# Kernel tuning notes

Hardware: AMD Instinct MI355X
Metric: run time of the kernel (lower is better)

## Reference

```python
import jax, jax.numpy as jnp
from jax import lax

D_MODEL = 2048
BATCH = 2
SEQ = 4096
DEPTH = 4

N_MIXERS = 4
N_HEADS = 16
HEAD_DIM = D_MODEL // N_HEADS
MLA_HEADS = 16
MLA_Q_LORA = 512
MLA_KV_LORA = 512
MLA_NOPE = 128
MLA_ROPE = 64
MLA_V = 128
ROPE_THETA = 10000.0
HGRN_EXPAND = 128
HGRN_HEADS = D_MODEL // HGRN_EXPAND
HGRN_KDIM = HGRN_EXPAND
HGRN_VDIM = D_MODEL // HGRN_HEADS
HGRN_CHUNK = 64
Q_BLOCK = 128
MOBA_BLOCK = 256
MOBA_TOPK = 3
MOBA_Q_CHUNK = 16
D_FF = 4 * D_MODEL
ALPHA = float((2 * DEPTH) ** 0.25)
BETA = float((8 * DEPTH) ** -0.25)
LN_EPS = 1e-5
RMS_EPS = 1e-6
N_MLA_LAYERS = len(range(0, DEPTH, N_MIXERS))
N_HGRN_LAYERS = len(range(1, DEPTH, N_MIXERS))
N_SB_LAYERS = len(range(2, DEPTH, N_MIXERS))
N_MOBA_LAYERS = len(range(3, DEPTH, N_MIXERS))


F32 = jnp.float32


def layer_norm(x, g, b):
    xf = x.astype(F32)
    mu = jnp.mean(xf, axis=-1, keepdims=True)
    var = jnp.mean(jnp.square(xf - mu), axis=-1, keepdims=True)
    y = (xf - mu) * lax.rsqrt(var + LN_EPS) * g.astype(F32) + b.astype(F32)
    return y.astype(x.dtype)


def rms_norm(x, g):
    xf = x.astype(F32)
    y = xf * lax.rsqrt(jnp.mean(jnp.square(xf), axis=-1, keepdims=True) + RMS_EPS) * g.astype(F32)
    return y.astype(x.dtype)


def rope_cos_sin(S):
    inv = 1.0 / (ROPE_THETA ** (jnp.arange(0, MLA_ROPE, 2, dtype=F32) / MLA_ROPE))
    ang = jnp.arange(S, dtype=F32)[:, None] * inv[None, :]
    return jnp.cos(ang), jnp.sin(ang)


def apply_rope(x, cos, sin):
    x1, x2 = x[..., : MLA_ROPE // 2], x[..., MLA_ROPE // 2:]
    y = jnp.concatenate([x1 * cos - x2 * sin, x2 * cos + x1 * sin], axis=-1)
    return y.astype(x.dtype)


def causal_softmax_attention(q, k, v, scale):
    B, H, S, dk = q.shape
    nq = S // Q_BLOCK
    qb = q.reshape(B, H, nq, Q_BLOCK, dk).transpose(2, 0, 1, 3, 4)
    key_pos = jnp.arange(S)

    def one_block(args):
        q_blk, i = args
        s = jnp.einsum('bhqd,bhkd->bhqk', q_blk, k).astype(F32) * scale
        q_pos = i * Q_BLOCK + jnp.arange(Q_BLOCK)
        s = jnp.where(key_pos[None, :] <= q_pos[:, None], s, -jnp.inf)
        p = jax.nn.softmax(s, axis=-1).astype(v.dtype)
        return jnp.einsum('bhqk,bhkd->bhqd', p, v)

    o = lax.map(one_block, (qb, jnp.arange(nq)))
    return o.transpose(1, 0, 3, 2, 4).reshape(B, S, H, v.shape[-1])


def mla_mixer(x, w_in, q_norm, kv_norm, w_uq, w_ukv, w_o):
    B, S, _ = x.shape
    h = x @ w_in
    cq = h[..., :MLA_Q_LORA]
    ckv = h[..., MLA_Q_LORA:MLA_Q_LORA + MLA_KV_LORA]
    k_rope = h[..., MLA_Q_LORA + MLA_KV_LORA:]
    cq = rms_norm(cq, q_norm)
    ckv = rms_norm(ckv, kv_norm)
    q = (cq @ w_uq).reshape(B, S, MLA_HEADS, MLA_NOPE + MLA_ROPE)
    kv = (ckv @ w_ukv).reshape(B, S, MLA_HEADS, MLA_NOPE + MLA_V)
    q_nope, q_rope = q[..., :MLA_NOPE], q[..., MLA_NOPE:]
    k_nope, v = kv[..., :MLA_NOPE], kv[..., MLA_NOPE:]
    cos, sin = rope_cos_sin(S)
    q_rope = apply_rope(q_rope, cos[:, None, :], sin[:, None, :])
    k_rope = apply_rope(k_rope, cos, sin)
    k_rope = jnp.broadcast_to(k_rope[:, :, None, :], (B, S, MLA_HEADS, MLA_ROPE))
    q = jnp.concatenate([q_nope, q_rope], axis=-1).transpose(0, 2, 1, 3)
    k = jnp.concatenate([k_nope, k_rope], axis=-1).transpose(0, 2, 1, 3)
    v = v.transpose(0, 2, 1, 3)
    o = causal_softmax_attention(q, k, v, (MLA_NOPE + MLA_ROPE) ** -0.5)
    return o.reshape(B, S, MLA_HEADS * MLA_V) @ w_o


def hgrn2_mixer(x, w_in, lb, o_norm, w_o):
    B, S, D = x.shape
    q, f_pre, i_in, g = jnp.split(x @ w_in, 4, axis=-1)
    lb = lb.astype(F32)
    log_f = jnp.logaddexp(jnp.log(lb), jnp.log1p(-lb) + jax.nn.log_sigmoid(f_pre.astype(F32)))
    k = -jnp.expm1(log_f)
    n = S // HGRN_CHUNK

    def chunks(t, dh):
        return t.astype(F32).reshape(B, n, HGRN_CHUNK, HGRN_HEADS, dh).transpose(1, 0, 3, 2, 4)

    xs = (chunks(q, HGRN_KDIM), chunks(k, HGRN_KDIM), chunks(i_in, HGRN_VDIM), chunks(log_f, HGRN_KDIM))
    causal = jnp.tril(jnp.ones((HGRN_CHUNK, HGRN_CHUNK), dtype=bool))

    def step(state, inp):
        qc, kc, vc, lf = inp
        b = jnp.cumsum(lf, axis=2)
        diff = b[:, :, :, None, :] - b[:, :, None, :, :]
        decay = jnp.exp(jnp.where(causal[:, :, None], diff, -jnp.inf))
        a = jnp.sum(qc[:, :, :, None, :] * kc[:, :, None, :, :] * decay, axis=-1)
        o = (jnp.einsum('bhts,bhsv->bhtv', a, vc)
             + jnp.einsum('bhtd,bhdv->bhtv', qc * jnp.exp(b), state))
        b_end = b[:, :, -1, :]
        state = (jnp.exp(b_end)[..., None] * state
                 + jnp.einsum('bhsd,bhsv->bhdv', kc * jnp.exp(b_end[:, :, None, :] - b), vc))
        return state, o

    state0 = jnp.zeros((B, HGRN_HEADS, HGRN_KDIM, HGRN_VDIM), F32)
    _, o = lax.scan(step, state0, xs)
    o = o.transpose(1, 0, 3, 2, 4).reshape(B, S, HGRN_HEADS, HGRN_VDIM)
    o = rms_norm(o, o_norm.reshape(HGRN_HEADS, HGRN_VDIM))
    o = o.reshape(B, S, D).astype(x.dtype) * jax.nn.silu(g)
    return o @ w_o


def stick_breaking_attention(q, k, v):
    B, H, S, d = q.shape
    scale = d ** -0.5
    nq = S // Q_BLOCK
    qb = q.reshape(B, H, nq, Q_BLOCK, d).transpose(2, 0, 1, 3, 4)
    key_pos = jnp.arange(S)

    def one_block(args):
        q_blk, i = args
        z = jnp.einsum('bhqd,bhkd->bhqk', q_blk, k).astype(F32) * scale
        q_pos = i * Q_BLOCK + jnp.arange(Q_BLOCK)
        strict = key_pos[None, :] < q_pos[:, None]
        log_1m = jnp.where(strict, jax.nn.log_sigmoid(-z), 0.0)
        after = lax.cumsum(log_1m, axis=3, reverse=True) - log_1m
        w = jnp.where(strict, jnp.exp(jax.nn.log_sigmoid(z) + after), 0.0).astype(v.dtype)
        return jnp.einsum('bhqk,bhkd->bhqd', w, v)

    o = lax.map(one_block, (qb, jnp.arange(nq)))
    return o.transpose(1, 0, 3, 2, 4).reshape(B, S, H, d)


def stick_breaking_mixer(x, w_in, w_o):
    B, S, D = x.shape
    q, k, v = jnp.split(x @ w_in, 3, axis=-1)
    heads = lambda t: t.reshape(B, S, N_HEADS, HEAD_DIM).transpose(0, 2, 1, 3)
    o = stick_breaking_attention(heads(q), heads(k), heads(v))
    return o.reshape(B, S, D) @ w_o


def moba_attention(q, k, v):
    B, H, S, d = q.shape
    s_pad = -(-S // MOBA_BLOCK) * MOBA_BLOCK
    pad = ((0, 0), (0, 0), (0, s_pad - S), (0, 0))
    q, k, v = jnp.pad(q, pad), jnp.pad(k, pad), jnp.pad(v, pad)
    nb = s_pad // MOBA_BLOCK
    k_sel = min(MOBA_TOPK, nb)
    scale = d ** -0.5
    k_blocks = k.reshape(B, H, nb, MOBA_BLOCK, d)
    v_blocks = v.reshape(B, H, nb, MOBA_BLOCK, d)
    k_mean = jnp.mean(k_blocks.astype(F32), axis=3)
    gate = jnp.einsum('bhsd,bhnd->bhsn', q.astype(F32), k_mean)
    q_blk = jnp.arange(s_pad) // MOBA_BLOCK
    fully_past = jnp.arange(nb)[None, :] < q_blk[:, None]
    gate = jnp.where(fully_past, gate, -jnp.inf)
    _, sel = lax.top_k(gate, k_sel)
    n_chunks = s_pad // MOBA_Q_CHUNK
    q_c = q.reshape(B, H, n_chunks, MOBA_Q_CHUNK, d).transpose(2, 0, 1, 3, 4)
    sel_c = sel.reshape(B, H, n_chunks, MOBA_Q_CHUNK, k_sel).transpose(2, 0, 1, 3, 4)
    b_idx = jnp.arange(B)[:, None, None, None]
    h_idx = jnp.arange(H)[None, :, None, None]
    n_g = k_sel * MOBA_BLOCK

    def one_chunk(args):
        qb, sb, ci = args
        start = ci * MOBA_Q_CHUNK
        blk = start // MOBA_BLOCK
        q_pos = start + jnp.arange(MOBA_Q_CHUNK)
        k_g = k_blocks[b_idx, h_idx, sb]
        v_g = v_blocks[b_idx, h_idx, sb]
        s_g = jnp.einsum('bhqd,bhqrkd->bhqrk', qb, k_g).astype(F32) * scale
        valid = jnp.arange(k_sel) < blk
        s_g = jnp.where(valid[None, None, None, :, None], s_g, -jnp.inf)
        k_own = lax.dynamic_slice_in_dim(k, blk * MOBA_BLOCK, MOBA_BLOCK, axis=2)
        v_own = lax.dynamic_slice_in_dim(v, blk * MOBA_BLOCK, MOBA_BLOCK, axis=2)
        s_own = jnp.einsum('bhqd,bhkd->bhqk', qb, k_own).astype(F32) * scale
        own_pos = blk * MOBA_BLOCK + jnp.arange(MOBA_BLOCK)
        s_own = jnp.where(own_pos[None, :] <= q_pos[:, None], s_own, -jnp.inf)
        logits = jnp.concatenate([s_g.reshape(B, H, MOBA_Q_CHUNK, n_g), s_own], axis=-1)
        p = jax.nn.softmax(logits, axis=-1).astype(v.dtype)
        p_g = p[..., :n_g].reshape(B, H, MOBA_Q_CHUNK, k_sel, MOBA_BLOCK)
        return (jnp.einsum('bhqrk,bhqrkd->bhqd', p_g, v_g)
                + jnp.einsum('bhqk,bhkd->bhqd', p[..., n_g:], v_own))

    o = lax.map(one_chunk, (q_c, sel_c, jnp.arange(n_chunks)))
    o = o.transpose(1, 0, 3, 2, 4).reshape(B, s_pad, H, d)
    return o[:, :S]


def moba_mixer(x, w_in, w_o):
    B, S, D = x.shape
    q, k, v = jnp.split(x @ w_in, 3, axis=-1)
    heads = lambda t: t.reshape(B, S, N_HEADS, HEAD_DIM).transpose(0, 2, 1, 3)
    o = moba_attention(heads(q), heads(k), heads(v))
    return o.reshape(B, S, D) @ w_o


def sq_relu_mlp(x, w1, w2):
    return jnp.square(jax.nn.relu(x @ w1)) @ w2


def setup_inputs(seed: int = 0) -> dict:
    key = jax.random.key(seed)
    ks = jax.random.split(key, 20)

    def dense(k, shape, fan_in, scale=1.0):
        return jax.random.normal(k, shape, F32) * (scale * fan_in ** -0.5)

    def gain(k, shape):
        return 1.0 + 0.05 * jax.random.normal(k, shape, F32)

    D = D_MODEL
    mla_in_w = MLA_Q_LORA + MLA_KV_LORA + MLA_ROPE
    return {
        "x": jax.random.normal(ks[0], (BATCH, SEQ, D), F32),
        "mla_w_in": dense(ks[1], (N_MLA_LAYERS, D, mla_in_w), D),
        "mla_q_norm": gain(ks[2], (N_MLA_LAYERS, MLA_Q_LORA)),
        "mla_kv_norm": gain(ks[3], (N_MLA_LAYERS, MLA_KV_LORA)),
        "mla_w_uq": dense(ks[4], (N_MLA_LAYERS, MLA_Q_LORA, MLA_HEADS * (MLA_NOPE + MLA_ROPE)), MLA_Q_LORA),
        "mla_w_ukv": dense(ks[5], (N_MLA_LAYERS, MLA_KV_LORA, MLA_HEADS * (MLA_NOPE + MLA_V)), MLA_KV_LORA),
        "mla_w_o": dense(ks[6], (N_MLA_LAYERS, MLA_HEADS * MLA_V, D), MLA_HEADS * MLA_V, BETA),
        "hgrn_w_in": dense(ks[7], (N_HGRN_LAYERS, D, 4 * D), D),
        "hgrn_lb_logits": 0.1 * jax.random.normal(ks[8], (DEPTH, D), F32),
        "hgrn_o_norm": gain(ks[9], (N_HGRN_LAYERS, D)),
        "hgrn_w_o": dense(ks[10], (N_HGRN_LAYERS, D, D), D, BETA),
        "sb_w_in": dense(ks[11], (N_SB_LAYERS, D, 3 * D), D),
        "sb_w_o": dense(ks[12], (N_SB_LAYERS, D, D), D, BETA),
        "moba_w_in": dense(ks[13], (N_MOBA_LAYERS, D, 3 * D), D),
        "moba_w_o": dense(ks[14], (N_MOBA_LAYERS, D, D), D, BETA),
# ... rest of the reference not shown
```

## Files before the change

### kernel.hip

```cpp
#include <hip/hip_runtime.h>
#include <hip/hip_cooperative_groups.h>
#include <cstdio>
#include <cstdint>
namespace cg = cooperative_groups;

namespace pg8 {
#define PG8_LAS __attribute__((address_space(3)))
typedef unsigned short bf16_t;
typedef short bf16x8 __attribute__((ext_vector_type(8)));
typedef float f32x4 __attribute__((ext_vector_type(4)));
typedef unsigned u32x4 __attribute__((ext_vector_type(4)));
constexpr int BM = 256, BK = 64, HALF = 128, HTB = HALF * BK * 2  , STAGE_BYTES = 8 * HTB, NXCD = 8, WGM = 8;

__host__ __device__ __forceinline__ int lds_byte(int r, int c) { const int st = (r >> 4) * 2 + (c >> 5), rr = r & 15, cc = c & 31, ob = rr * 64 + cc * 2; return st * 1024 + (ob ^ (((ob >> 9) & 1) << 5)); }
__host__ __device__ __forceinline__ void stage_rc(int b, int& R, int& C) { const int st = b / 1024, sb = b % 1024, swz = sb ^ (((sb >> 9) & 1) << 5); R = (st >> 1) * 16 + swz / 64; C = (st & 1) * 32 + (swz % 64) / 2; }
__host__ __device__ __forceinline__ int perm32(int rho) { const int n = rho >> 4, i = rho & 15; return 8 * (i >> 2) + 4 * n + (i & 3); }

struct Unit { int pm, pn; };
struct Gemm { const bf16_t* A; const bf16_t* Bt; int M, N, K; };

struct StaticOrder {
    int nM, nN, nwg, G, c;
    __host__ __device__ void init(int M, int N, int G_, int c_) { nM = M / BM; nN = N / BM; nwg = nM * nN; G = G_; c = c_; }
    __host__ __device__ bool next(int i, Unit& u) const {
// ... 153 lines not shown
#pragma unroll
            for (int b = 0; b < 2; ++b)
#pragma unroll
                for (int m = 0; m < 4; ++m)
#pragma unroll
                    for (int n = 0; n < 2; ++n) acc[a][b][m][n] = (f32x4){0.f, 0.f, 0.f, 0.f};
        cur = nxt; cA = nA; cB = nB; ++ui;
        if constexpr (ALIGN_EPI) { if (wr == 1) PG8_BAR; }
    }
    PG8_WAIT_V(0);
    if constexpr (!ALIGN_EPI) { if (wr == 0) PG8_BAR; }
    PG8_BAR;
    if constexpr (Epi::AFTER_DRAIN) { E.fused(acc, cur, wr, wc, fr, fq, lds, wid, lane); S.done(cur); }
#undef PG8_SA
#undef PG8_SB
#undef PG8_STAGE
#undef PG8_LDA
#undef PG8_LDB
#undef PG8_MMA
#undef PG8_WAIT_V
#undef PG8_WAIT_L
#undef PG8_BAR
#undef PG8_SCHED
}
}

#define LAS __attribute__((address_space(3)))
typedef unsigned short bf16_t;
typedef float f32x4 __attribute__((ext_vector_type(4)));
typedef float f32x16 __attribute__((ext_vector_type(16)));
typedef short bf16x8 __attribute__((ext_vector_type(8)));
typedef short s16x4 __attribute__((ext_vector_type(4)));
typedef unsigned u32x4 __attribute__((ext_vector_type(4)));
typedef unsigned u32x2 __attribute__((ext_vector_type(2)));
using pg8::cvtpk;
#define MFMA32(a, b, c) __builtin_amdgcn_mfma_f32_32x32x16_bf16((a), (b), (c), 0, 0, 0)

constexpr int T = 8192, SEQ = 4096, D = 2048, FF = 8192, NH = 16;
constexpr float ALPHA = 1.681792830507429f;
constexpr float LN_EPS = 1e-5f, RMS_EPS = 1e-6f;
constexpr float LOG2E = 1.4426950408889634f;

constexpr size_t MiB = 1u << 20;
constexpr size_t WS_ROPE = 1 * MiB, WS_LB = 2 * MiB, WS_KMEAN = 3 * MiB;
constexpr size_t WS_W_MLAIN = 4 * MiB, WS_W_UQ = 9 * MiB, WS_W_UK = 12 * MiB, WS_W_UV = 14 * MiB, WS_W_MLAO = 16 * MiB;
constexpr size_t WS_W_HGIN = 24 * MiB, WS_W_HGO = 56 * MiB, WS_W_SBIN = 64 * MiB, WS_W_SBO = 88 * MiB, WS_W_MBIN = 96 * MiB, WS_W_MBO = 120 * MiB;
constexpr size_t WS_W1 = 128 * MiB, WS_W2 = 256 * MiB;
constexpr size_t WS_H32 = 384 * MiB, WS_HB = 448 * MiB, WS_BIG = 480 * MiB, WS_MIX = 608 * MiB;
constexpr size_t WS_H0 = WS_MIX, WS_CQN = WS_MIX + 20 * MiB, WS_CKVN = WS_MIX + 28 * MiB, WS_KR = WS_MIX + 36 * MiB, WS_Q3 = WS_MIX + 40 * MiB, WS_KN = WS_MIX + 88 * MiB, WS_VT = WS_MIX + 120 * MiB, WS_O = WS_MIX + 152 * MiB;
constexpr size_t WS_Q = WS_MIX, WS_K = WS_MIX + 32 * MiB;
constexpr size_t WS_QT = WS_MIX, WS_OI = WS_MIX + 32 * MiB, WS_DELTA = WS_MIX + 96 * MiB, WS_DEC = WS_MIX + 160 * MiB, WS_GO = WS_MIX + 162 * MiB;
constexpr size_t WS_END = WS_MIX + 200 * MiB;
static_assert(WS_END <= 1024 * MiB, "workspace");

constexpr int LDS_BYTES = 155648;
constexpr int NWAVES = 8;

__device__ __forceinline__ float bflo(unsigned u) { return __uint_as_float(u << 16); }
__device__ __forceinline__ float bfhi(unsigned u) { return __uint_as_float(u & 0xffff0000u); }
__device__ __forceinline__ float bf2f(unsigned short b) { return __uint_as_float(((unsigned)b) << 16); }
__device__ __forceinline__ unsigned short f2bf(float f) { return (unsigned short)(cvtpk(f, 0.f) & 0xffffu); }
__device__ __forceinline__ float wave_sum(float v) {
#pragma unroll
    for (int o = 1; o < 64; o <<= 1) v += __shfl_xor(v, o);
    return v;
}
__device__ __forceinline__ float xhalf(float v) {
    auto rr = __builtin_amdgcn_permlane32_swap(__float_as_uint(v), __float_as_uint(v), false, false);
    return __uint_as_float((threadIdx.x & 32) ? rr[0] : rr[1]);
}
__device__ __forceinline__ int crow(int r, int hi) { return (r & 3) + 8 * (r >> 2) + 4 * hi; }

struct Params { const float* in[19]; float* out; unsigned char* ws; int ph_lo, ph_hi; };

__device__ __forceinline__ int srccol(int mode, int n) {
    if (mode == 0) return n;
    if (mode == 1) { if (n < 2048) return (n >> 7) * 192 + (n & 127); const int r = n - 2048, h = r >> 6, q = r & 63; return h * 192 + 128 + (q >> 1) + 32 * (q & 1); }
    if (mode == 2) return (n >> 7) * 256 + (n & 127);
    if (mode == 3) return (n >> 7) * 256 + 128 + (n & 127);
    if (n < 1024) return n;
    if (n < 1088) { const int r = n - 1024; return 1024 + (r >> 1) + 32 * (r & 1); }
    return -1;
}
__device__ __forceinline__ void tr_job(const float* W, int K, int Nsrc, int Ndst, bf16_t* WT, int mode, LAS float* scr, int gw, int NGW, int lane) {
    const int nblk = Ndst / 32, nitems = (K / 64) * nblk;
    for (int it = gw; it < nitems; it += NGW) {
        const int kb = it / nblk, nb = it % nblk, k0 = 64 * kb, n0 = 32 * nb;
        const int sc = srccol(mode, n0 + (lane & 31));
#pragma unroll 8
        for (int i = 0; i < 32; ++i) { const int kk = 2 * i + (lane >> 5); scr[kk * 33 + (lane & 31)] = sc >= 0 ? W[(size_t)(k0 + kk) * Nsrc + sc] : 0.f; }
        asm volatile("s_waitcnt lgkmcnt(0)" ::: "memory");
        const int c = lane & 7;
#pragma unroll
        for (int j = 0; j < 4; ++j) { const int n = (lane >> 3) + 8 * j; const LAS float* s = scr + (8 * c) * 33 + n;
            u32x4 o; o.x = cvtpk(s[0 * 33], s[1 * 33]); o.y = cvtpk(s[2 * 33], s[3 * 33]); o.z = cvtpk(s[4 * 33], s[5 * 33]); o.w = cvtpk(s[6 * 33], s[7 * 33]);
            *(u32x4*)(WT + (size_t)(n0 + n) * K + k0 + 8 * c) = o; }
        asm volatile("s_waitcnt lgkmcnt(0)" ::: "memory");
    }
}

__device__ __forceinline__ void phase_prologue(const Params& p, LAS unsigned char* lds, int vcu, int G) {
    const int tid = threadIdx.x, lane = tid & 63, wave = tid >> 6;
    const int gw = vcu * NWAVES + wave, NGW = G * NWAVES;
    LAS float* scr = (LAS float*)(lds + wave * 8704);
    unsigned char* ws = p.ws;
    tr_job(p.in[1], 2048, 1088, 1280, (bf16_t*)(ws + WS_W_MLAIN), 4, scr, gw, NGW, lane);
    tr_job(p.in[4], 512, 3072, 3072, (bf16_t*)(ws + WS_W_UQ), 1, scr, gw, NGW, lane);
    tr_job(p.in[5], 512, 4096, 2048, (bf16_t*)(ws + WS_W_UK), 2, scr, gw, NGW, lane);
    tr_job(p.in[5], 512, 4096, 2048, (bf16_t*)(ws + WS_W_UV), 3, scr, gw, NGW, lane);
    tr_job(p.in[6], 2048, 2048, 2048, (bf16_t*)(ws + WS_W_MLAO), 0, scr, gw, NGW, lane);
    tr_job(p.in[7], 2048, 8192, 8192, (bf16_t*)(ws + WS_W_HGIN), 0, scr, gw, NGW, lane);
    tr_job(p.in[10], 2048, 2048, 2048, (bf16_t*)(ws + WS_W_HGO), 0, scr, gw, NGW, lane);
    tr_job(p.in[11], 2048, 6144, 6144, (bf16_t*)(ws + WS_W_SBIN), 0, scr, gw, NGW, lane);
    tr_job(p.in[12], 2048, 2048, 2048, (bf16_t*)(ws + WS_W_SBO), 0, scr, gw, NGW, lane);
    tr_job(p.in[13], 2048, 6144, 6144, (bf16_t*)(ws + WS_W_MBIN), 0, scr, gw, NGW, lane);
    tr_job(p.in[14], 2048, 2048, 2048, (bf16_t*)(ws + WS_W_MBO), 0, scr, gw, NGW, lane);
    for (int l = 0; l < 4; ++l) {
        tr_job(p.in[17] + (size_t)l * D * FF, D, FF, FF, (bf16_t*)(ws + WS_W1) + (size_t)l * D * FF, 0, scr, gw, NGW, lane);
        tr_job(p.in[18] + (size_t)l * D * FF, FF, D, D, (bf16_t*)(ws + WS_W2) + (size_t)l * D * FF, 0, scr, gw, NGW, lane);
    }
    { const f32x4* x4 = (const f32x4*)p.in[0]; u32x2* hb = (u32x2*)(ws + WS_HB); const int gt = vcu * 512 + tid, NT = G * 512;
      for (int i = gt; i < T * D / 4; i += NT) { const f32x4 v = x4[i]; u32x2 o; o.x = cvtpk(v[0], v[1]); o.y = cvtpk(v[2], v[3]); hb[i] = o; } }
    { float* rt = (float*)(ws + WS_ROPE); const int gt = vcu * 512 + tid, NT = G * 512;
      for (int e = gt; e < SEQ * 32; e += NT) { const int pos = e >> 5, i = e & 31;
          const float inv = 1.0f / exp2f((float)i * (13.287712379549449f / 32.0f));
          const float ang = (float)pos * inv;
          const double rev = (double)ang * 0.15915494309189535; const float fr = (float)(rev - floor(rev));
          rt[2 * e] = __builtin_amdgcn_cosf(fr); rt[2 * e + 1] = __builtin_amdgcn_sinf(fr); } }
    { float* lb = (float*)(ws + WS_LB); const float* lg = p.in[8]; const int gt = vcu * 512 + tid;
      if (gt < D) { const float a0 = lg[gt], a1 = lg[D + gt], a2 = lg[2 * D + gt], a3 = lg[3 * D + gt]; const float mx = fmaxf(fmaxf(a0, a1), fmaxf(a2, a3));
          const float e0 = expf(a0 - mx), e1 = expf(a1 - mx), e2 = expf(a2 - mx), e3 = expf(a3 - mx); lb[gt] = e1 / (e0 + e1 + e2 + e3); } }
}

__device__ __forceinline__ void phase_ln(const float* Z, const float* g, const float* bt, float* H, bf16_t* HB, int vcu, int G) {
    const int tid = threadIdx.x, lane = tid & 63, wave = tid >> 6; const int gw = vcu * NWAVES + wave, NGW = G * NWAVES;
    for (int m = gw; m < T; m += NGW) {
        const f32x4* zr = (const f32x4*)(Z + (size_t)m * D) + lane; f32x4 v[8]; float s = 0.f;
#pragma unroll
        for (int j = 0; j < 8; ++j) { v[j] = zr[64 * j]; s += (v[j][0] + v[j][1]) + (v[j][2] + v[j][3]); }
        const float mean = wave_sum(s) * (1.f / D); float s2 = 0.f;
#pragma unroll
        for (int j = 0; j < 8; ++j) { v[j] = v[j] - mean; s2 += (v[j][0] * v[j][0] + v[j][1] * v[j][1]) + (v[j][2] * v[j][2] + v[j][3] * v[j][3]); }
        const float rstd = 1.f / sqrtf(wave_sum(s2) * (1.f / D) + LN_EPS);
        f32x4* hr = (f32x4*)(H + (size_t)m * D) + lane; u32x2* br = HB ? (u32x2*)(HB + (size_t)m * D) + lane : nullptr;
#pragma unroll
        for (int j = 0; j < 8; ++j) { const f32x4 gg = ((const f32x4*)g)[lane + 64 * j], bb = ((const f32x4*)bt)[lane + 64 * j]; const f32x4 y = v[j] * rstd * gg + bb;
            hr[64 * j] = y; if (br) { u32x2 o; o.x = cvtpk(y[0], y[1]); o.y = cvtpk(y[2], y[3]); br[64 * j] = o; } }
    }
}
__device__ __forceinline__ void phase_mla_prep(const bf16_t* H0, const float* qn, const float* kvn, const float* rope, bf16_t* CQN, bf16_t* CKVN, bf16_t* KR, int vcu, int G) {
    const int tid = threadIdx.x, lane = tid & 63, wave = tid >> 6; const int gw = vcu * NWAVES + wave, NGW = G * NWAVES;
    for (int m = gw; m < T; m += NGW) {
        const bf16_t* row = H0 + (size_t)m * 1280;
#pragma unroll
        for (int part = 0; part < 2; ++part) {
            const u32x4 raw = *(const u32x4*)(row + part * 512 + 8 * lane);
            float v[8]; v[0] = bflo(raw.x); v[1] = bfhi(raw.x); v[2] = bflo(raw.y); v[3] = bfhi(raw.y); v[4] = bflo(raw.z); v[5] = bfhi(raw.z); v[6] = bflo(raw.w); v[7] = bfhi(raw.w);
            float ss = 0.f;
#pragma unroll
            for (int j = 0; j < 8; ++j) ss += v[j] * v[j];
            const float r = 1.f / sqrtf(wave_sum(ss) * (1.f / 512.f) + RMS_EPS);
            const float* gp = (part ? kvn : qn) + 8 * lane; const f32x4 g0 = *(const f32x4*)gp, g1 = *(const f32x4*)(gp + 4);
            u32x4 o; o.x = cvtpk(v[0] * r * g0[0], v[1] * r * g0[1]); o.y = cvtpk(v[2] * r * g0[2], v[3] * r * g0[3]); o.z = cvtpk(v[4] * r * g1[0], v[5] * r * g1[1]); o.w = cvtpk(v[6] * r * g1[2], v[7] * r * g1[3]);
            *(u32x4*)((part ? CKVN : CQN) + (size_t)m * 512 + 8 * lane) = o;
        }
        if (lane < 32) { const unsigned raw = *(const unsigned*)(row + 1024 + 2 * lane); const float x1 = bflo(raw), x2 = bfhi(raw); const int pos = m & (SEQ - 1);
            const float c = rope[((size_t)pos * 32 + lane) * 2], s = rope[((size_t)pos * 32 + lane) * 2 + 1];
            *(unsigned*)(KR + (size_t)m * 64 + 2 * lane) = cvtpk(x1 * c - x2 * s, x2 * c + x1 * s); }
    }
}
__device__ __forceinline__ void phase_kmean(const bf16_t* K, float* KM, LAS unsigned char* lds, int vcu, int G) {
    const int tid = threadIdx.x; LAS float* red = (LAS float*)lds;
    for (int u = vcu; u < 512; u += G) { const int bh = u >> 4, blk = u & 15, b = bh >> 4, h = bh & 15;
        const int d = tid & 127, part = tid >> 7; float s = 0.f;
        const bf16_t* kp = K + (size_t)(b * SEQ + blk * 256 + part * 64) * D + h * 128 + d;
        for (int r = 0; r < 64; ++r) s += bf2f(kp[(size_t)r * D]);
        red[part * 128 + d] = s; __syncthreads();
        if (tid < 128) KM[(size_t)u * 128 + tid] = (red[tid] + red[128 + tid] + red[256 + tid] + red[384 + tid]) * (1.f / 256.f);
        __syncthreads(); }
}

struct AttnArgs { const bf16_t* Q; int ldq; const bf16_t* K; const bf16_t* Kr; const bf16_t* VT; bf16_t* O; const float* KM; };
constexpr float NEGBIG = -1.0e30f;

template <int MODE>
__device__ __forceinline__ void attn_unit(LAS unsigned char* lds, const AttnArgs& A, int b, int h, int qb) {
    constexpr int DK = MODE == 0 ? 192 : 128, ND = DK / 16, CPK = DK / 8, KP = DK * 2, KTB = 64 * KP, VP = 128, VTB = 128 * VP, BUF = KTB + VTB, NKC = (64 * CPK) / 512, MISC = 2 * BUF;
    const int tid = threadIdx.x, lane = tid & 63, wave = __builtin_amdgcn_readfirstlane(tid >> 6), r32 = lane & 31, hi = lane >> 5;
    const int q0 = qb * 256, qw0 = q0 + wave * 32, qi = qw0 + r32;
    const size_t tokq = (size_t)b * SEQ + qi;
    bf16x8 qf[ND];
#pragma unroll
    for (int d0 = 0; d0 < 8; ++d0) qf[d0] = *(const bf16x8*)(A.Q + tokq * A.ldq + h * 128 + 16 * d0 + 8 * hi);
    LAS unsigned char* qlds = lds + MISC + (MODE == 2 ? 8192 : 0) + wave * 8192 + lane * 16;
    if constexpr (MODE != 1) {
#pragma unroll
        for (int d0 = 0; d0 < 8; ++d0) *(LAS bf16x8*)(qlds + d0 * 1024) = qf[d0];
    }
    const bf16_t* qrp = A.Q + tokq * A.ldq + 2048 + h * 64 + 8 * hi;
    unsigned sel = 0u, umask = 0u; int nT = (q0 + 256) / 64;
    if constexpr (MODE == 2) {
        const int blk = qb;
// ... 39 lines not shown
    for (int i = 0; i < 4; ++i)
#pragma unroll
        for (int r = 0; r < 16; ++r) o[i][r] = 0.f;
    float mrun = NEGBIG, lrun = 0.f, carry = 0.f;

    ATT_DMA(tile_base(0), 0); ATT_WAIT();
    for (int n = 0; n < nT; ++n) {
        const int kbase = tile_base(n), bufoff = (n & 1) * BUF;
        if (n + 1 < nT) ATT_DMA(tile_base(n + 1), ((n + 1) & 1) * BUF);
        bool active, causal = false, off = false;
        if constexpr (MODE == 0) { active = kbase <= qw0 + 31; causal = kbase + 63 > qw0; }
        else if constexpr (MODE == 1) { active = kbase <= qw0 + 31; }
        else { if (n < 4) { active = kbase <= qw0 + 31; causal = kbase + 63 > qw0; }
               else { const int jb = kbase >> 8; off = ((sel >> jb) & 1u) == 0u; active = __ballot(!off) != 0ull; } }
        if (active) {
            f32x16 s0, s1;
#pragma unroll
            for (int r = 0; r < 16; ++r) { s0[r] = 0.f; s1[r] = 0.f; }
            const LAS unsigned char* kb = lds + bufoff + r32 * KP; const int fxk = DK == 128 ? (r32 & 15) : ((r32 >> 1) & 7);
            bf16x8 qr[4];
            if constexpr (MODE == 0) { const bf16_t* qq = qrp; asm volatile("" : "+v"(qq));
#pragma unroll
                for (int e = 0; e < 4; ++e) qr[e] = *(const bf16x8*)(qq + 16 * e); }
#pragma unroll
            for (int d0 = 0; d0 < ND; ++d0) { const int ko = ((2 * d0 + hi) ^ fxk) << 4; const bf16x8 k0 = *(const LAS bf16x8*)(kb + ko), k1 = *(const LAS bf16x8*)(kb + 32 * KP + ko);
                bf16x8 qv;
                if constexpr (MODE != 1) { if (d0 < 8) qv = *(const LAS bf16x8*)(qlds + d0 * 1024); else qv = qr[d0 & 3]; } else qv = qf[d0];
                s0 = MFMA32(k0, qv, s0); s1 = MFMA32(k1, qv, s1); }
            bf16x8 pb[4];
            if constexpr (MODE == 1) {
                float X[32], LZ[32];
#pragma unroll
                for (int i = 0; i < 32; ++i) { const float z = i < 16 ? s0[i & 15] : s1[i & 15]; const int key = kbase + 8 * (i >> 2) + 4 * hi + (i & 3); const bool strict = key < qi;
                    const float u = __builtin_amdgcn_exp2f(-fabsf(z)); const float sp = fmaxf(z, 0.f) + __builtin_amdgcn_logf(1.f + u);
                    X[i] = strict ? -sp : 0.f; LZ[i] = strict ? (z - sp) : NEGBIG; }
                float gs[8], og[8];
#pragma unroll
                for (int g = 0; g < 8; ++g) { gs[g] = (X[4 * g] + X[4 * g + 1]) + (X[4 * g + 2] + X[4 * g + 3]); og[g] = xhalf(gs[g]); }
                float run = carry;
#pragma unroll
                for (int g = 7; g >= 0; --g) { const float a3 = run + (hi ? 0.f : og[g]); const float a2 = a3 + X[4 * g + 3], a1 = a2 + X[4 * g + 2], a0 = a1 + X[4 * g + 1];
                    LZ[4 * g + 3] = __builtin_amdgcn_exp2f(LZ[4 * g + 3] + a3); LZ[4 * g + 2] = __builtin_amdgcn_exp2f(LZ[4 * g + 2] + a2);
                    LZ[4 * g + 1] = __builtin_amdgcn_exp2f(LZ[4 * g + 1] + a1); LZ[4 * g] = __builtin_amdgcn_exp2f(LZ[4 * g] + a0);
                    run += gs[g] + og[g]; }
                carry = run;
#pragma unroll
                for (int c = 0; c < 4; ++c) { u32x4 w; w.x = cvtpk(LZ[8 * c], LZ[8 * c + 1]); w.y = cvtpk(LZ[8 * c + 2], LZ[8 * c + 3]); w.z = cvtpk(LZ[8 * c + 4], LZ[8 * c + 5]); w.w = cvtpk(LZ[8 * c + 6], LZ[8 * c + 7]); pb[c] = __builtin_bit_cast(bf16x8, w); }
            } else {
                if (causal) {
#pragma unroll
                    for (int r = 0; r < 16; ++r) { const int key = kbase + crow(r, hi); if (key > qi) s0[r] = NEGBIG; if (key + 32 > qi) s1[r] = NEGBIG; }
                }
                if (MODE == 2 && off) {
#pragma unroll
                    for (int r = 0; r < 16; ++r) { s0[r] = NEGBIG; s1[r] = NEGBIG; }
                }
                float mx = fmaxf(s0[0], s1[0]);
#pragma unroll
                for (int r = 1; r < 16; ++r) mx = fmaxf(mx, fmaxf(s0[r], s1[r]));
                mx = fmaxf(mx, xhalf(mx));
                const float mnew = fmaxf(mrun, mx), alpha = __builtin_amdgcn_exp2f(mrun - mnew); mrun = mnew;
                float ls = 0.f;
#pragma unroll
                for (int r = 0; r < 16; ++r) { s0[r] = __builtin_amdgcn_exp2f(s0[r] - mnew); s1[r] = __builtin_amdgcn_exp2f(s1[r] - mnew); ls += s0[r] + s1[r]; }
                lrun = lrun * alpha + ls;
#pragma unroll
                for (int i = 0; i < 4; ++i)
#pragma unroll
                    for (int r = 0; r < 16; ++r) o[i][r] *= alpha;
#pragma unroll
                for (int c = 0; c < 4; ++c) { u32x4 w;
                    if (c < 2) { w.x = cvtpk(s0[8 * c], s0[8 * c + 1]); w.y = cvtpk(s0[8 * c + 2], s0[8 * c + 3]); w.z = cvtpk(s0[8 * c + 4], s0[8 * c + 5]); w.w = cvtpk(s0[8 * c + 6], s0[8 * c + 7]); }
                    else { const int cc = c - 2; w.x = cvtpk(s1[8 * cc], s1[8 * cc + 1]); w.y = cvtpk(s1[8 * cc + 2], s1[8 * cc + 3]); w.z = cvtpk(s1[8 * cc + 4], s1[8 * cc + 5]); w.w = cvtpk(s1[8 * cc + 6], s1[8 * cc + 7]); }
                    pb[c] = __builtin_bit_cast(bf16x8, w); }
            }
            const LAS unsigned char* vb = lds + bufoff + KTB + r32 * VP + hi * 8; const int fxv = r32 & 7;
#pragma unroll
            for (int db = 0; db < 4; ++db)
#pragma unroll
                for (int c = 0; c < 4; ++c) { const s16x4 lo = *(const LAS s16x4*)(vb + db * 32 * VP + (((2 * c) ^ fxv) << 4)), h4 = *(const LAS s16x4*)(vb + db * 32 * VP + (((2 * c + 1) ^ fxv) << 4));
                    const bf16x8 vf = {lo[0], lo[1], lo[2], lo[3], h4[0], h4[1], h4[2], h4[3]};
                    o[db] = MFMA32(vf, pb[c], o[db]); }
        }
        ATT_WAIT();
    }
#undef ATT_DMA
#undef ATT_WAIT
    float inv = 1.f;
    if constexpr (MODE != 1) { const float lt = lrun + xhalf(lrun); inv = 1.f / lt; }
    bf16_t* orow = A.O + tokq * D + h * 128 + 4 * hi;
#pragma unroll
    for (int db = 0; db < 4; ++db)
#pragma unroll
        for (int g = 0; g < 4; ++g) { u32x2 w; w.x = cvtpk(o[db][4 * g] * inv, o[db][4 * g + 1] * inv); w.y = cvtpk(o[db][4 * g + 2] * inv, o[db][4 * g + 3] * inv);
            *(u32x2*)(orow + 32 * db + 8 * g) = w; }
}

template <int MODE>
__device__ __forceinline__ void phase_attn(LAS unsigned char* lds, const AttnArgs& A, int vcu, int G) {
    if constexpr (MODE == 2) { for (int u = vcu; u < 512; u += G) { const int blk = 15 - (u >> 5), bh = u & 31; attn_unit<2>(lds, A, bh >> 4, bh & 15, blk); } }
    else { for (int it = vcu; it < 256; it += G) { const int bh = it >> 3, s = it & 7; attn_unit<MODE>(lds, A, bh >> 4, bh & 15, 15 - s); attn_unit<MODE>(lds, A, bh >> 4, bh & 15, s); } }
}

__device__ __forceinline__ void hgrn_h1_unit(LAS unsigned char* lds, const bf16_t* BIG, const float* lb, bf16_t* QT, float* OI, bf16_t* DELTA, float* DEC, int unit) {
    constexpr int QA = 0, KA0 = 17408, KA1 = 26112, KHT = 43520, VTL = 60928, SEGO = 78336, RP = 272, VP = 136;
    const int tid = threadIdx.x, lane = tid & 63, wave = __builtin_amdgcn_readfirstlane(tid >> 6), r32 = lane & 31, hi = lane >> 5;
    const int bh = unit >> 6, c = unit & 63, b = bh >> 4, h = bh & 15;
    const int d = tid & 127, part = tid >> 7;
    const size_t tok0 = (size_t)b * SEQ + c * 64 + part * 16;
    LAS float* SEG = (LAS float*)(lds + SEGO);
    const float lbd = lb[h * 128 + d], oml = 1.f - lbd;
    float qv[16], bb[16], kv[16]; float run = 0.f; unsigned vp[8];
#pragma unroll
    for (int i = 0; i < 16; ++i) { const bf16_t* row = BIG + (tok0 + i) * 8192 + h * 128 + d;
        const float q = bf2f(row[0]), fp = bf2f(row[2048]); const unsigned short vraw = row[4096];
        const float e = __expf(-fp); const float sig = 1.f / (1.f + e); const float f = lbd + oml * sig;
        const float lf = __logf(f); const float k = oml * (1.f - sig);
        run += lf; bb[i] = run; qv[i] = q; kv[i] = k;
        if (i & 1) vp[i >> 1] |= ((unsigned)vraw) << 16; else vp[i >> 1] = vraw; }
    SEG[part * 128 + d] = run;
    { LAS unsigned char* vt = lds + VTL + d * VP + part * 32;
#pragma unroll
      for (int j = 0; j < 4; ++j) *(LAS u32x2*)(vt + 8 * j) = (u32x2){vp[2 * j], vp[2 * j + 1]}; }
    __syncthreads();
    const float s0 = SEG[d], s1 = SEG[128 + d], s2 = SEG[256 + d], s3 = SEG[384 + d];
    const float prefix = part == 0 ? 0.f : part == 1 ? s0 : part == 2 ? s0 + s1 : (s0 + s1) + s2;
    const float bend = ((s0 + s1) + s2) + s3, beta1 = s0 + s1, betaI = part >= 2 ? beta1 : 0.f;
    unsigned khp[8];
#pragma unroll
    for (int i = 0; i < 16; ++i) { const float bt = prefix + bb[i]; const int t = part * 16 + i;
        *(LAS bf16_t*)(lds + QA + t * RP + 2 * d) = f2bf(qv[i] * __expf(bt - betaI));
        QT[(tok0 + i) * D + h * 128 + d] = f2bf(qv[i] * __expf(bt));
        if (part < 2) *(LAS bf16_t*)(lds + KA0 + t * RP + 2 * d) = f2bf(kv[i] * __expf(fminf(-bt, 80.f)));
        *(LAS bf16_t*)(lds + KA1 + t * RP + 2 * d) = f2bf(kv[i] * __expf(fminf(beta1 - bt, 80.f)));
        const unsigned short kh = f2bf(kv[i] * __expf(bend - bt));
        if (i & 1) khp[i >> 1] |= ((unsigned)kh) << 16; else khp[i >> 1] = kh; }
    { LAS unsigned char* kt = lds + KHT + d * VP + part * 32;
#pragma unroll
      for (int j = 0; j < 4; ++j) *(LAS u32x2*)(kt + 8 * j) = (u32x2){khp[2 * j], khp[2 * j + 1]}; }
    if (part == 0) DEC[(size_t)unit * 128 + d] = __expf(bend);
    __syncthreads();
    const int tg = wave & 1, dblk = wave >> 1;
    f32x16 sA0, sA1;
#pragma unroll
    for (int r = 0; r < 16; ++r) { sA0[r] = 0.f; sA1[r] = 0.f; }
    { const LAS unsigned char* qa = lds + QA + (32 * tg + r32) * RP + 16 * hi; const LAS unsigned char* ka = lds + (tg ? KA1 : KA0) + r32 * RP + 16 * hi;
#pragma unroll
      for (int d0 = 0; d0 < 8; ++d0) { const bf16x8 qfr = *(const LAS bf16x8*)(qa + 32 * d0); const bf16x8 k0 = *(const LAS bf16x8*)(ka + 32 * d0);
          sA0 = MFMA32(k0, qfr, sA0);
          if (tg) { const bf16x8 k1 = *(const LAS bf16x8*)(ka + 32 * RP + 32 * d0); sA1 = MFMA32(k1, qfr, sA1); } } }
    if (tg == 0) {
#pragma unroll
        for (int r = 0; r < 16; ++r) if (crow(r, hi) > r32) sA0[r] = 0.f;
    } else {
#pragma unroll
        for (int r = 0; r < 16; ++r) if (crow(r, hi) > r32) sA1[r] = 0.f;
    }
    bf16x8 pb[4];
#pragma unroll
    for (int cc = 0; cc < 2; ++cc) { u32x4 w; w.x = cvtpk(sA0[8 * cc], sA0[8 * cc + 1]); w.y = cvtpk(sA0[8 * cc + 2], sA0[8 * cc + 3]); w.z = cvtpk(sA0[8 * cc + 4], sA0[8 * cc + 5]); w.w = cvtpk(sA0[8 * cc + 6], sA0[8 * cc + 7]); pb[cc] = __builtin_bit_cast(bf16x8, w);
        u32x4 w2; w2.x = cvtpk(sA1[8 * cc], sA1[8 * cc + 1]); w2.y = cvtpk(sA1[8 * cc + 2], sA1[8 * cc + 3]); w2.z = cvtpk(sA1[8 * cc + 4], sA1[8 * cc + 5]); w2.w = cvtpk(sA1[8 * cc + 6], sA1[8 * cc + 7]); pb[2 + cc] = __builtin_bit_cast(bf16x8, w2); }
    bf16x8 vf[4];
    { const LAS unsigned char* vb = lds + VTL + (32 * dblk + r32) * VP + 8 * hi;
#pragma unroll
      for (int cc = 0; cc < 4; ++cc) { const s16x4 lo = *(const LAS s16x4*)(vb + 32 * cc), h4 = *(const LAS s16x4*)(vb + 32 * cc + 16); vf[cc] = (bf16x8){lo[0], lo[1], lo[2], lo[3], h4[0], h4[1], h4[2], h4[3]}; } }
    f32x16 oi;
#pragma unroll
// ... 224 lines not shown
```

Baseline: 4.986 ms.

## Vectorize weight transpose-convert and early-exit stick-breaking attention once carry saturates

```diff
diff --git a/kernel.hip b/kernel.hip
--- a/kernel.hip
+++ b/kernel.hip
@@ -259,10 +259,10 @@
     if (n < 1088) { const int r = n - 1024; return 1024 + (r >> 1) + 32 * (r & 1); }
     return -1;
 }
-__device__ __forceinline__ void tr_job(const float* W, int K, int Nsrc, int Ndst, bf16_t* WT, int mode, LAS float* scr, int gw, int NGW, int lane) {
-    const int nblk = Ndst / 32, nitems = (K / 64) * nblk;
+__device__ __forceinline__ void tr_job(const float* W, int K, int Nsrc, int nlo, int nhi, bf16_t* WT, int mode, LAS float* scr, int gw, int NGW, int lane) {
+    const int nblk = (nhi - nlo) / 32, nitems = (K / 64) * nblk;
     for (int it = gw; it < nitems; it += NGW) {
-        const int kb = it / nblk, nb = it % nblk, k0 = 64 * kb, n0 = 32 * nb;
+        const int kb = it / nblk, nb = it % nblk, k0 = 64 * kb, n0 = nlo + 32 * nb;
         const int sc = srccol(mode, n0 + (lane & 31));
 #pragma unroll 8
         for (int i = 0; i < 32; ++i) { const int kk = 2 * i + (lane >> 5); scr[kk * 33 + (lane & 31)] = sc >= 0 ? W[(size_t)(k0 + kk) * Nsrc + sc] : 0.f; }
@@ -276,25 +276,41 @@
     }
 }
 
+__device__ __forceinline__ void tr_fast(const float* W, int K, int Nsrc, bf16_t* WT, int mode, int nlo, int nhi, int gw, int NGW, int lane) {
+    const int kg = lane >> 4, ng = lane & 15; const int nblk = (nhi - nlo) / 64, kblk = K / 128, nitems = nblk * kblk;
+    for (int it = gw; it < nitems; it += NGW) {
+        const int nb = it / kblk, kb = it - nb * kblk; const int n = nlo + nb * 64 + 4 * ng; const int sc = srccol(mode, n);
+        const float* src = W + (size_t)(kb * 128 + 8 * kg) * Nsrc + sc; bf16_t* dst = WT + (size_t)n * K + kb * 128 + 8 * kg;
+#pragma unroll
+        for (int sub = 0; sub < 4; ++sub) { f32x4 v[8];
+#pragma unroll
+            for (int e = 0; e < 8; ++e) v[e] = __builtin_nontemporal_load((const f32x4*)(src + (size_t)(sub * 32 + e) * Nsrc));
+#pragma unroll
+            for (int i = 0; i < 4; ++i) { u32x4 o; o.x = cvtpk(v[0][i], v[1][i]); o.y = cvtpk(v[2][i], v[3][i]); o.z = cvtpk(v[4][i], v[5][i]); o.w = cvtpk(v[6][i], v[7][i]);
+                *(u32x4*)(dst + (size_t)i * K + sub * 32) = o; } }
+    }
+}
 __device__ __forceinline__ void phase_prologue(const Params& p, LAS unsigned char* lds, int vcu, int G) {
     const int tid = threadIdx.x, lane = tid & 63, wave = tid >> 6;
     const int gw = vcu * NWAVES + wave, NGW = G * NWAVES;
     LAS float* scr = (LAS float*)(lds + wave * 8704);
     unsigned char* ws = p.ws;
-    tr_job(p.in[1], 2048, 1088, 1280, (bf16_t*)(ws + WS_W_MLAIN), 4, scr, gw, NGW, lane);
-    tr_job(p.in[4], 512, 3072, 3072, (bf16_t*)(ws + WS_W_UQ), 1, scr, gw, NGW, lane);
-    tr_job(p.in[5], 512, 4096, 2048, (bf16_t*)(ws + WS_W_UK), 2, scr, gw, NGW, lane);
-    tr_job(p.in[5], 512, 4096, 2048, (bf16_t*)(ws + WS_W_UV), 3, scr, gw, NGW, lane);
-    tr_job(p.in[6], 2048, 2048, 2048, (bf16_t*)(ws + WS_W_MLAO), 0, scr, gw, NGW, lane);
-    tr_job(p.in[7], 2048, 8192, 8192, (bf16_t*)(ws + WS_W_HGIN), 0, scr, gw, NGW, lane);
-    tr_job(p.in[10], 2048, 2048, 2048, (bf16_t*)(ws + WS_W_HGO), 0, scr, gw, NGW, lane);
-    tr_job(p.in[11], 2048, 6144, 6144, (bf16_t*)(ws + WS_W_SBIN), 0, scr, gw, NGW, lane);
-    tr_job(p.in[12], 2048, 2048, 2048, (bf16_t*)(ws + WS_W_SBO), 0, scr, gw, NGW, lane);
-    tr_job(p.in[13], 2048, 6144, 6144, (bf16_t*)(ws + WS_W_MBIN), 0, scr, gw, NGW, lane);
-    tr_job(p.in[14], 2048, 2048, 2048, (bf16_t*)(ws + WS_W_MBO), 0, scr, gw, NGW, lane);
+    tr_fast(p.in[1], 2048, 1088, (bf16_t*)(ws + WS_W_MLAIN), 4, 0, 1024, gw, NGW, lane);
+    tr_job(p.in[1], 2048, 1088, 1024, 1280, (bf16_t*)(ws + WS_W_MLAIN), 4, scr, gw, NGW, lane);
+    tr_fast(p.in[4], 512, 3072, (bf16_t*)(ws + WS_W_UQ), 1, 0, 2048, gw, NGW, lane);
+    tr_job(p.in[4], 512, 3072, 2048, 3072, (bf16_t*)(ws + WS_W_UQ), 1, scr, gw, NGW, lane);
+    tr_fast(p.in[5], 512, 4096, (bf16_t*)(ws + WS_W_UK), 2, 0, 2048, gw, NGW, lane);
+    tr_fast(p.in[5], 512, 4096, (bf16_t*)(ws + WS_W_UV), 3, 0, 2048, gw, NGW, lane);
+    tr_fast(p.in[6], 2048, 2048, (bf16_t*)(ws + WS_W_MLAO), 0, 0, 2048, gw, NGW, lane);
+    tr_fast(p.in[7], 2048, 8192, (bf16_t*)(ws + WS_W_HGIN), 0, 0, 8192, gw, NGW, lane);
+    tr_fast(p.in[10], 2048, 2048, (bf16_t*)(ws + WS_W_HGO), 0, 0, 2048, gw, NGW, lane);
+    tr_fast(p.in[11], 2048, 6144, (bf16_t*)(ws + WS_W_SBIN), 0, 0, 6144, gw, NGW, lane);
+    tr_fast(p.in[12], 2048, 2048, (bf16_t*)(ws + WS_W_SBO), 0, 0, 2048, gw, NGW, lane);
+    tr_fast(p.in[13], 2048, 6144, (bf16_t*)(ws + WS_W_MBIN), 0, 0, 6144, gw, NGW, lane);
+    tr_fast(p.in[14], 2048, 2048, (bf16_t*)(ws + WS_W_MBO), 0, 0, 2048, gw, NGW, lane);
     for (int l = 0; l < 4; ++l) {
-        tr_job(p.in[17] + (size_t)l * D * FF, D, FF, FF, (bf16_t*)(ws + WS_W1) + (size_t)l * D * FF, 0, scr, gw, NGW, lane);
-        tr_job(p.in[18] + (size_t)l * D * FF, FF, D, D, (bf16_t*)(ws + WS_W2) + (size_t)l * D * FF, 0, scr, gw, NGW, lane);
+        tr_fast(p.in[17] + (size_t)l * D * FF, D, FF, (bf16_t*)(ws + WS_W1) + (size_t)l * D * FF, 0, 0, FF, gw, NGW, lane);
+        tr_fast(p.in[18] + (size_t)l * D * FF, FF, D, (bf16_t*)(ws + WS_W2) + (size_t)l * D * FF, 0, 0, D, gw, NGW, lane);
     }
     { const f32x4* x4 = (const f32x4*)p.in[0]; u32x2* hb = (u32x2*)(ws + WS_HB); const int gt = vcu * 512 + tid, NT = G * 512;
       for (int i = gt; i < T * D / 4; i += NT) { const f32x4 v = x4[i]; u32x2 o; o.x = cvtpk(v[0], v[1]); o.y = cvtpk(v[2], v[3]); hb[i] = o; } }
@@ -500,7 +516,14 @@
                     const bf16x8 vf = {lo[0], lo[1], lo[2], lo[3], h4[0], h4[1], h4[2], h4[3]};
                     o[db] = MFMA32(vf, pb[c], o[db]); }
         }
-        ATT_WAIT();
+        if constexpr (MODE == 1) {
+            volatile LAS unsigned* slot = (volatile LAS unsigned*)(lds + MISC) + (n & 1) * 8;
+            const bool wdone = __all(carry < -152.f);
+            if (lane == 0) slot[wave] = wdone ? 1u : 0u;
+            ATT_WAIT();
+            const unsigned alld = slot[0] & slot[1] & slot[2] & slot[3] & slot[4] & slot[5] & slot[6] & slot[7];
+            if (alld) break;
+        } else ATT_WAIT();
     }
 #undef ATT_DMA
 #undef ATT_WAIT
```

After: 4.391 ms. 11.9% less time.
